# Optimization experiments

Hardware: AMD Instinct MI355X
Metric: run time of the kernel (lower is better)

The kernel has to match this reference:

```python
"""Hybrid bidirectional encoder trunk, two layers, applied with shared weights to two request batches.

Inputs: x_prompt (BATCH, SEQ, D_MODEL), x_sample (DEC_BATCH, DEC_SEQ, D_MODEL), plus per-layer weights.
Outputs: (y_prompt (BATCH, SEQ, D_MODEL), y_sample (DEC_BATCH, DEC_SEQ, D_MODEL)).
Even layers: one combined input projection split into bidirectional gated linear attention (GLA, chunked,
low-rank decay gates, 4 heads) and FNet Fourier mixing (4 channel groups), concatenated into one output projection.
Odd layers: grouped-query softmax attention with QK RMS-norm and 2-D axial rotary positions, 128-query blocks.
Every layer is followed by a SwiGLU FFN; all sub-layers are pre-RMSNorm residual.
"""
import jax, jax.numpy as jnp
from jax import lax
import numpy as np

D_MODEL = 1024
BATCH = 8
SEQ = 4096
DEPTH = 2
DEC_BATCH = 8
DEC_SEQ = 2048

GRID_W = 64
NORM_EPS = 1e-6
GLA_HEADS = 4
GLA_DK = 64
GLA_DV = 128
GLA_RANK = 16
GLA_GATE_NORM = 16.0
GLA_CHUNK = 64
FNET_GROUPS = 4
FNET_GW = 128
ATTN_HEADS = 8
KV_HEADS = 2
HEAD_DIM = 128
ROPE_THETA = 10000.0
Q_BLOCK = 128
FFN_HIDDEN = -(-8 * D_MODEL // (3 * 256)) * 256
AB_IN = 2 * GLA_HEADS * GLA_DK + 2 * GLA_HEADS * GLA_DV + 2 * GLA_RANK + FNET_GROUPS * FNET_GW
AB_OUT = GLA_HEADS * GLA_DV + FNET_GROUPS * FNET_GW
C_IN = (ATTN_HEADS + 2 * KV_HEADS) * HEAD_DIM


def rms_norm(x, gain):
    xf = x.astype(jnp.float32)
    y = xf * lax.rsqrt(jnp.mean(xf * xf, axis=-1, keepdims=True) + NORM_EPS)
    return (y * gain.astype(jnp.float32)).astype(x.dtype)


def gla_direction(q, k, v, g):
    b_, s_, h_, dk = q.shape
    dv = v.shape[-1]
    n = s_ // GLA_CHUNK
    qc = q.reshape(b_, n, GLA_CHUNK, h_, dk)
    kc = k.reshape(b_, n, GLA_CHUNK, h_, dk)
    vc = v.reshape(b_, n, GLA_CHUNK, h_, dv)
    gc = g.reshape(b_, n, GLA_CHUNK, h_, dk)
    bcum = jnp.cumsum(gc, axis=2)
    q_in = qc * jnp.exp(bcum)
    k_in = kc * jnp.exp(-bcum)
    lower = jnp.tril(jnp.ones((GLA_CHUNK, GLA_CHUNK), dtype=bool))
    att = jnp.where(lower, jnp.einsum('bnihd,bnjhd->bnhij', q_in, k_in), 0.0)
    o_intra = jnp.einsum('bnhij,bnjhe->bnihe', att, vc)
    b_last = bcum[:, :, -1]
    d_state = jnp.einsum('bnjhd,bnjhe->bnhde', kc * jnp.exp(b_last[:, :, None] - bcum), vc)

    def step(state, inp):
        ds, dec = inp
        return dec[..., None] * state + ds, state

    init = jnp.zeros((b_, h_, dk, dv), jnp.float32)
    _, s_prev = lax.scan(step, init, (jnp.moveaxis(d_state, 1, 0), jnp.moveaxis(jnp.exp(b_last), 1, 0)))
    s_prev = jnp.moveaxis(s_prev, 0, 1)
    o_inter = jnp.einsum('bnihd,bnhde->bnihe', q_in, s_prev)
    return (o_intra + o_inter).reshape(b_, s_, h_, dv)


def ab_mixer(x, norm_g, w_in, up_f, bias_f, up_b, bias_b, out_g, w_out):
    b_, s_, _ = x.shape
    f32 = jnp.float32
    h = rms_norm(x, norm_g)
    sizes = [GLA_HEADS * GLA_DK, GLA_HEADS * GLA_DK, GLA_HEADS * GLA_DV, GLA_HEADS * GLA_DV, GLA_RANK, GLA_RANK]
    cuts = [int(c) for c in np.cumsum(sizes)]
    q, k, v, r, lf, lb, f = jnp.split(h @ w_in, cuts, axis=-1)
    q = q.astype(f32).reshape(b_, s_, GLA_HEADS, GLA_DK) * (GLA_DK ** -0.5)
    k = k.astype(f32).reshape(b_, s_, GLA_HEADS, GLA_DK)
    v = v.astype(f32).reshape(b_, s_, GLA_HEADS, GLA_DV)
    g_f = (jax.nn.log_sigmoid(lf.astype(f32) @ up_f.astype(f32) + bias_f.astype(f32)) / GLA_GATE_NORM).reshape(b_, s_, GLA_HEADS, GLA_DK)
    g_b = (jax.nn.log_sigmoid(lb.astype(f32) @ up_b.astype(f32) + bias_b.astype(f32)) / GLA_GATE_NORM).reshape(b_, s_, GLA_HEADS, GLA_DK)
    o_f = gla_direction(q, k, v, g_f)
    o_b = jnp.flip(gla_direction(jnp.flip(q, 1), jnp.flip(k, 1), jnp.flip(v, 1), jnp.flip(g_b, 1)), 1)
    o = rms_norm(o_f + o_b, out_g).reshape(b_, s_, GLA_HEADS * GLA_DV) * jax.nn.silu(r.astype(f32))
    fg = f.astype(f32).reshape(b_, s_, FNET_GROUPS, FNET_GW)
    fo = jnp.real(jnp.fft.fft2(fg, axes=(1, 3), norm='ortho')).reshape(b_, s_, FNET_GROUPS * FNET_GW)
    mixed = jnp.concatenate([o, fo], axis=-1).astype(x.dtype) @ w_out
    return x + mixed


def axial_angles(s_):
    rows = s_ // GRID_W
    row_idx = jnp.repeat(jnp.arange(rows), GRID_W).astype(jnp.float32)
    col_idx = jnp.tile(jnp.arange(GRID_W), rows).astype(jnp.float32)
    half = HEAD_DIM // 2
    inv = ROPE_THETA ** (-jnp.arange(0, half, 2, dtype=jnp.float32) / half)
    return row_idx[:, None] * inv[None, :], col_idx[:, None] * inv[None, :]


def rope_rotate(x, ang):
    m = ang.shape[-1]
    x1, x2 = x[..., :m], x[..., m:]
    c = jnp.cos(ang)[:, None, :]
    s = jnp.sin(ang)[:, None, :]
    return jnp.concatenate([x1 * c - x2 * s, x2 * c + x1 * s], axis=-1)


def apply_axial_rope(x, ang_row, ang_col):
    half = HEAD_DIM // 2
    xf = x.astype(jnp.float32)
    out = jnp.concatenate([rope_rotate(xf[..., :half], ang_row), rope_rotate(xf[..., half:], ang_col)], axis=-1)
    return out.astype(x.dtype)


def c_mixer(x, norm_g, w_in, qn_g, kn_g, w_out):
    b_, s_, _ = x.shape
    h = rms_norm(x, norm_g)
    q, k, v = jnp.split(h @ w_in, [ATTN_HEADS * HEAD_DIM, (ATTN_HEADS + KV_HEADS) * HEAD_DIM], axis=-1)
    q = rms_norm(q.reshape(b_, s_, ATTN_HEADS, HEAD_DIM), qn_g)
    k = rms_norm(k.reshape(b_, s_, KV_HEADS, HEAD_DIM), kn_g)
    v = v.reshape(b_, s_, KV_HEADS, HEAD_DIM)
    ang_row, ang_col = axial_angles(s_)
    q = apply_axial_rope(q, ang_row, ang_col)
    k = apply_axial_rope(k, ang_row, ang_col)
    group = ATTN_HEADS // KV_HEADS
    nblk = s_ // Q_BLOCK
    qb = jnp.moveaxis(q.reshape(b_, nblk, Q_BLOCK, KV_HEADS, group, HEAD_DIM), 1, 0)
    scale = HEAD_DIM ** -0.5

    def block(qblk):
        sc = jnp.einsum('bqkgd,bskd->bkgqs', qblk, k).astype(jnp.float32) * scale
        pr = jax.nn.softmax(sc, axis=-1).astype(v.dtype)
        return jnp.einsum('bkgqs,bskd->bqkgd', pr, v)

    o = lax.map(block, qb)
    o = jnp.moveaxis(o, 0, 1).reshape(b_, s_, ATTN_HEADS * HEAD_DIM)
    return x + o @ w_out


def swiglu_ffn(x, norm_g, w_gate, w_up, w_down):
    h = rms_norm(x, norm_g)
    return x + (jax.nn.silu(h @ w_gate) * (h @ w_up)) @ w_down


def trunk(x, ab_norm, ab_w_in, gla_up_f, gla_bias_f, gla_up_b, gla_bias_b, gla_out_norm, ab_w_out,
          c_norm, c_w_in, c_q_norm, c_k_norm, c_w_out, ffn_norm, ffn_w_gate, ffn_w_up, ffn_w_down):
    for i in range(DEPTH):
        j = i // 2
        if i % 2 == 0:
            x = ab_mixer(x, ab_norm[j], ab_w_in[j], gla_up_f[j], gla_bias_f[j], gla_up_b[j], gla_bias_b[j],
                         gla_out_norm[j], ab_w_out[j])
        else:
            x = c_mixer(x, c_norm[j], c_w_in[j], c_q_norm[j], c_k_norm[j], c_w_out[j])
        x = swiglu_ffn(x, ffn_norm[i], ffn_w_gate[i], ffn_w_up[i], ffn_w_down[i])
    return x


def setup_inputs(seed: int = 0) -> dict:
    key = jax.random.key(seed)
    ks = jax.random.split(key, 24)
    ne = (DEPTH + 1) // 2
    no = DEPTH // 2
    f32 = jnp.float32

    def nrm(k, shape, scale):
        return jax.random.normal(k, shape, f32) * scale

    def gain(k, shape):
        return 1.0 + 0.01 * jax.random.normal(k, shape, f32)

    return {
        'x_prompt': nrm(ks[0], (BATCH, SEQ, D_MODEL), 1.0),
        'x_sample': nrm(ks[1], (DEC_BATCH, DEC_SEQ, D_MODEL), 1.0),
        'ab_norm': gain(ks[2], (ne, D_MODEL)),
        'ab_w_in': nrm(ks[3], (ne, D_MODEL, AB_IN), D_MODEL ** -0.5),
        'gla_up_f': nrm(ks[4], (ne, GLA_RANK, GLA_HEADS * GLA_DK), GLA_RANK ** -0.5),
        'gla_bias_f': nrm(ks[5], (ne, GLA_HEADS * GLA_DK), 0.1),
        'gla_up_b': nrm(ks[6], (ne, GLA_RANK, GLA_HEADS * GLA_DK), GLA_RANK ** -0.5),
        'gla_bias_b': nrm(ks[7], (ne, GLA_HEADS * GLA_DK), 0.1),
        'gla_out_norm': gain(ks[8], (ne, GLA_DV)),
        'ab_w_out': nrm(ks[9], (ne, AB_OUT, D_MODEL), AB_OUT ** -0.5),
        'c_norm': gain(ks[10], (no, D_MODEL)),
        'c_w_in': nrm(ks[11], (no, D_MODEL, C_IN), D_MODEL ** -0.5),
        'c_q_norm': gain(ks[12], (no, HEAD_DIM)),
        'c_k_norm': gain(ks[13], (no, HEAD_DIM)),
        'c_w_out': nrm(ks[14], (no, ATTN_HEADS * HEAD_DIM, D_MODEL), (ATTN_HEADS * HEAD_DIM) ** -0.5),
        'ffn_norm': gain(ks[15], (DEPTH, D_MODEL)),
        'ffn_w_gate': nrm(ks[16], (DEPTH, D_MODEL, FFN_HIDDEN), D_MODEL ** -0.5),
        'ffn_w_up': nrm(ks[17], (DEPTH, D_MODEL, FFN_HIDDEN), D_MODEL ** -0.5),
        'ffn_w_down': nrm(ks[18], (DEPTH, FFN_HIDDEN, D_MODEL), FFN_HIDDEN ** -0.5),
    }


def reference(x_prompt, x_sample, ab_norm, ab_w_in, gla_up_f, gla_bias_f, gla_up_b, gla_bias_b, gla_out_norm,
              ab_w_out, c_norm, c_w_in, c_q_norm, c_k_norm, c_w_out, ffn_norm, ffn_w_gate, ffn_w_up, ffn_w_down):
    y_prompt = trunk(x_prompt, ab_norm, ab_w_in, gla_up_f, gla_bias_f, gla_up_b, gla_bias_b, gla_out_norm, ab_w_out,
                     c_norm, c_w_in, c_q_norm, c_k_norm, c_w_out, ffn_norm, ffn_w_gate, ffn_w_up, ffn_w_down)
    y_sample = trunk(x_sample, ab_norm, ab_w_in, gla_up_f, gla_bias_f, gla_up_b, gla_bias_b, gla_out_norm, ab_w_out,
                     c_norm, c_w_in, c_q_norm, c_k_norm, c_w_out, ffn_norm, ffn_w_gate, ffn_w_up, ffn_w_down)
    return (y_prompt, y_sample)
```

## Files before the change

### kernel.hip

```cpp
#include <hip/hip_runtime.h>
#include <hip/hip_cooperative_groups.h>
#include <cstdio>
#include <cstdint>
namespace cg = cooperative_groups;
#define DEVI __device__ __forceinline__
namespace pg8 {
#define PG8_LAS __attribute__((address_space(3)))
typedef unsigned short bf16_t;
typedef short bf16x8 __attribute__((ext_vector_type(8)));
typedef float f32x4 __attribute__((ext_vector_type(4)));
typedef unsigned u32x4 __attribute__((ext_vector_type(4)));
constexpr int BM = 256, BK = 64, HALF = 128, HTB = HALF * BK * 2  , STAGE_BYTES = 8 * HTB, NXCD = 8, WGM = 8;

__host__ __device__ __forceinline__ int lds_byte(int r, int c) { const int st = (r >> 4) * 2 + (c >> 5), rr = r & 15, cc = c & 31, ob = rr * 64 + cc * 2; return st * 1024 + (ob ^ (((ob >> 9) & 1) << 5)); }
__host__ __device__ __forceinline__ void stage_rc(int b, int& R, int& C) { const int st = b / 1024, sb = b % 1024, swz = sb ^ (((sb >> 9) & 1) << 5); R = (st >> 1) * 16 + swz / 64; C = (st & 1) * 32 + (swz % 64) / 2; }
__host__ __device__ __forceinline__ int perm32(int rho) { const int n = rho >> 4, i = rho & 15; return 8 * (i >> 2) + 4 * n + (i & 3); }

struct Unit { int pm, pn; };
struct Gemm { const bf16_t* A; const bf16_t* Bt; int M, N, K; };

struct StaticOrder {
    int nM, nN, nwg, G, c;
    __host__ __device__ void init(int M, int N, int G_, int c_) { nM = M / BM; nN = N / BM; nwg = nM * nN; G = G_; c = c_; }
    __host__ __device__ bool next(int i, Unit& u) const {
// ... 170 lines not shown
constexpr size_t WS_END = WS_BIG + 264 * MiB;
constexpr size_t OUT_YTPC = 0, OUT_YTPS = 32 * MiB, OUT_YTSC = 64 * MiB, OUT_YTSS = 80 * MiB, OUT_DST = 96 * MiB;

DEVI float bf2f(bf16_t x) { return __uint_as_float(((unsigned)x) << 16); }
DEVI unsigned pk2(float lo, float hi) { f32x2_t v = {lo, hi}; bf16x2_t b = __builtin_convertvector(v, bf16x2_t); return __builtin_bit_cast(unsigned, b); }
DEVI bf16_t f2bf(float f) { return (bf16_t)(pk2(f, 0.f) & 0xffffu); }
DEVI u32x4 pk8(f32x4 a, f32x4 b) { u32x4 w; w.x = pk2(a[0], a[1]); w.y = pk2(a[2], a[3]); w.z = pk2(b[0], b[1]); w.w = pk2(b[2], b[3]); return w; }
DEVI float wave_sum(float v) {
#pragma unroll
    for (int o = 1; o < 64; o <<= 1) v += __shfl_xor(v, o);
    return v;
}
DEVI float logsig(float z) { return fminf(z, 0.f) - __logf(1.f + __expf(-fabsf(z))); }
DEVI float silu(float z) { return z * __builtin_amdgcn_rcpf(1.f + __expf(-z)); }

enum { EM_AB1, EM_AB1T, EM_FNETP, EM_FNETS, EM_RESIN, EM_RES, EM_GLU, EM_QKV };
template <int MODE, bool NEXT = false> struct Epi {
    static constexpr bool PERM = true, AFTER_DRAIN = false;
    bf16_t* O0; bf16_t* O1; bf16_t* O2; float* F0; const float* X0; const float* X1; const float* B0; const float* B1;
    const float* SQI; float* SQO; bf16_t* XBN; const float* GN;
    DEVI float rstd_of(int row) const { return rsqrtf(SQI[row] * (1.f / 1024.f) + EPS); }
    DEVI void operator()(const f32x4 (&acc)[2][2][4][2], const pg8::Unit& u, int wr, int wc, int fr, int fq) const {
        const int rbase = u.pm * 256 + wr * 64 + fr, cb = wc * 32 + 8 * fq;
        f32x4 ga[2][2];
        if constexpr (NEXT) {
#pragma unroll
            for (int bj = 0; bj < 2; ++bj) { ga[bj][0] = *(const f32x4*)(GN + u.pn * 256 + bj * 128 + cb); ga[bj][1] = *(const f32x4*)(GN + u.pn * 256 + bj * 128 + cb + 4); } }
        if constexpr (MODE == EM_AB1T) {
#pragma unroll
            for (int bj = 0; bj < 2; ++bj) { const f32x4 s0 = *(const f32x4*)(SQI + u.pn * 256 + bj * 128 + cb), s1 = *(const f32x4*)(SQI + u.pn * 256 + bj * 128 + cb + 4);
// ... 62 lines not shown
                                *(u32x4*)(XBN + (size_t)row * 1024 + u.pn * 256 + c) = pk8(x0 * ga[bj][0], x1 * ga[bj][1]); }
                        } else if constexpr (MODE == EM_QKV) {
                            bf16_t* dst;
                            if (u.pn < 4) dst = O0 + (size_t)row * 1024 + u.pn * 256 + c;
                            else if (u.pn == 4) dst = O1 + (size_t)row * 256 + c;
                            else dst = O2 + (size_t)row * 256 + c;
                            *(u32x4*)dst = pk8(v0, v1);
                        }
                    }
                    if constexpr (NEXT) { ssq += __shfl_xor(ssq, 16); ssq += __shfl_xor(ssq, 32); if (fq == 0) atomicAdd(SQO + row, ssq); }
                }
            }
    }
};

DEVI void p_fold(const float* win, const float* upf, const float* upb, float* FF, float* FG, float* tab, int gw, int NGW, int lane) {
    if (threadIdx.x < 128) tab[threadIdx.x] = cospif((float)threadIdx.x * (1.f / 64.f));
    __syncthreads();
    for (int it = gw; it < 1024 * 16; it += NGW) {
        const int k = it >> 4, cb = it & 15, cc = cb * 64 + lane, part = cc >> 9, g = (cc >> 7) & 3, l = cc & 127;
        const float* wr = win + (size_t)k * 2080 + 1568 + g * 128;
        const int sh = part ? 96 : 0;
        float acc = 0.f;
#pragma unroll 8
        for (int w = 0; w < 128; ++w) acc += wr[w] * tab[(w * l + sh) & 127];
        FF[(size_t)k * 1024 + cc] = acc;
    }
    for (int it = gw; it < 1024 * 8; it += NGW) {
        const int k = it >> 3, nb = it & 7, n = nb * 64 + lane, dir = n >> 8, nn = n & 255;
        const float* wr = win + (size_t)k * 2080 + 1536 + dir * 16;
        const float* up = dir ? upb : upf;
        float acc = 0.f;
#pragma unroll
        for (int r = 0; r < 16; ++r) acc += wr[r] * up[r * 256 + nn];
        FG[(size_t)k * 512 + n] = acc;
    }
    __syncthreads();
}
DEVI void p_dft(bf16_t* C, bf16_t* Sn, int S, int logS, int gt, int NGT) {
    const int lri = logS - 3;
    const long total = (long)(S / 2) << lri;
    const float nrm = rsqrtf((float)S * 128.f), xs = 2.f / (float)S;
    for (long it = gt; it < 2 * total; it += NGT) {
        const int part = it >= total; const long i2 = part ? it - total : it;
        const int k = (int)(i2 >> lri), s0 = (int)(i2 & ((1 << lri) - 1)) * 8;
        float v[8];
#pragma unroll
        for (int j = 0; j < 8; ++j) { const int idx = (k * (s0 + j)) & (S - 1); const float x = (float)idx * xs; v[j] = (part ? sinpif(x) : cospif(x)) * nrm; }
        u32x4 w; w.x = pk2(v[0], v[1]); w.y = pk2(v[2], v[3]); w.z = pk2(v[4], v[5]); w.w = pk2(v[6], v[7]);
        *(u32x4*)((part ? Sn : C) + (size_t)k * S + s0) = w;
    }
}
DEVI void p_fcombine(const bf16_t* PC, const bf16_t* PS, bf16_t* MIX, int tokbase, int S, int logSH, int gt, int NGT) {
    const int total = 8 << (logSH + 6);
    for (int it = gt; it < total; it += NGT) {
        const int ch = it & 63, k = (it >> 6) & ((1 << logSH) - 1), b = it >> (6 + logSH);
        const u32x4 pc = *(const u32x4*)(PC + ((size_t)(b << logSH) + k) * 512 + ch * 8), ps = *(const u32x4*)(PS + ((size_t)(b << logSH) + k) * 512 + ch * 8);
        u32x4 lo, hi;
#pragma unroll
        for (int j = 0; j < 4; ++j) { const float c0 = __uint_as_float(pc[j] << 16), c1 = __uint_as_float(pc[j] & 0xffff0000u), s0 = __uint_as_float(ps[j] << 16), s1 = __uint_as_float(ps[j] & 0xffff0000u);
            lo[j] = pk2(c0 - s0, c1 - s1); hi[j] = pk2(c0 + s0, c1 + s1); }
        *(u32x4*)(MIX + (size_t)(tokbase + b * S + k) * 1024 + 512 + ch * 8) = lo;
        if (k) *(u32x4*)(MIX + (size_t)(tokbase + b * S + S - k) * 1024 + 512 + ch * 8) = hi;
    }
}
DEVI void p_fmid(const bf16_t* YC, bf16_t* MIX, int tokbase, int S, int gw, int NGW, int lane) {
    const float nrm = rsqrtf((float)S * 128.f);
    for (int r = gw; r < 4096; r += NGW) {
        const bf16_t* row = YC + (size_t)r * S; float acc = 0.f;
        for (int s0 = lane * 8; s0 < S; s0 += 512) { const u32x4 w = *(const u32x4*)(row + s0);
#pragma unroll
            for (int j = 0; j < 4; ++j) acc += __uint_as_float(w[j] << 16) - __uint_as_float(w[j] & 0xffff0000u); }
        acc = wave_sum(acc);
        if (lane == 0) MIX[(size_t)(tokbase + (r >> 9) * S + S / 2) * 1024 + 512 + (r & 511)] = f2bf(acc * nrm);
    }
}
DEVI void p_norm(const float* src0, const float* src1, const float* gain, bf16_t* H, float* SQ, int gw, int NGW, int lane) {
    f32x4 gv[4];
// ... 27 lines not shown
    const int kb = r / nblk, nb = r - kb * nblk, n0 = nb * 32;
    int d0 = drow + n0;
    if (MAP == 1) d0 = (n0 >> 7) * 256 + (n0 & 127);
    if (MAP == 2) d0 = (n0 >> 7) * 256 + 128 + (n0 & 127);
    tr_item(W, ld, col0, WT, K, d0, scale, scr, kb * 64, n0, lane);
    return true;
}

constexpr int GP = 144;
constexpr int L_QF = 0, L_QB = 9216, L_KF = 18432, L_KB = 27648, L_VT = 36864, L_ATF = 55296, L_ATB = 64512, L_SPF = 73728, L_SPB = 92160, L_SEG = 110592;
constexpr int L_KDF = 0, L_KDB = 9216;
DEVI int crow(int r, int hi) { return (r & 3) + 8 * (r >> 2) + 4 * hi; }
DEVI bf16x8 ldf(const unsigned char* base, int row, int ks, int hi) { return *(const bf16x8*)(base + row * GP + ks * 32 + hi * 16); }

#define LBAR() do { asm volatile("s_waitcnt lgkmcnt(0)" ::: "memory"); __builtin_amdgcn_s_barrier(); asm volatile("" ::: "memory"); } while (0)
struct GlaLd { float gf[8], gb[8]; bf16_t qh[8], kh[8], vh[16]; u32x4 sp[4]; u32x4 r0, r1; };
template <bool FULL> DEVI void gla_load(GlaLd& L, int item, const bf16_t* QKVR, const float* G, const bf16_t* DST, int tid) {
    const int n = item >> 2, h = item & 3, tok0 = n * 64, d = tid & 63, sg = tid >> 6, e = tid & 127, s4 = tid >> 7;
#pragma unroll
    for (int i = 0; i < 8; ++i) { const float* p = G + (size_t)(tok0 + 8 * sg + i) * 512 + h * 64 + d; L.gf[i] = p[0]; L.gb[i] = p[256]; }
#pragma unroll
    for (int i = 0; i < 8; ++i) { const bf16_t* tr = QKVR + (size_t)(tok0 + 8 * sg + i) * 1536 + h * 64 + d; if (FULL) L.qh[i] = tr[0]; L.kh[i] = tr[256]; }
#pragma unroll
    for (int i = 0; i < 16; ++i) L.vh[i] = QKVR[(size_t)(tok0 + 16 * s4 + i) * 1536 + 512 + h * 128 + e];
    if (FULL) {
#pragma unroll
        for (int p = 0; p < 2; ++p) { const int row = (tid >> 3) + 64 * p, c = tid & 7;
            L.sp[2 * p] = *(const u32x4*)(DST + (size_t)(item * 2) * 8192 + row * 64 + c * 8); L.sp[2 * p + 1] = *(const u32x4*)(DST + (size_t)(item * 2 + 1) * 8192 + row * 64 + c * 8); }
        const int i = tid >> 3, s8 = tid & 7; const bf16_t* rp = QKVR + (size_t)(tok0 + i) * 1536 + 1024 + h * 128 + 16 * s8;
        L.r0 = *(const u32x4*)rp; L.r1 = *(const u32x4*)(rp + 8);
    }
}
DEVI void gla_prefix(const GlaLd& L, float* SEG, int tid, float (&bF)[8], float (&bB)[8], float& totF, float& totB) {
    const int d = tid & 63, sg = tid >> 6;
    bF[0] = L.gf[0];
#pragma unroll
    for (int i = 1; i < 8; ++i) bF[i] = bF[i - 1] + L.gf[i];
    bB[7] = L.gb[7];
#pragma unroll
    for (int i = 6; i >= 0; --i) bB[i] = bB[i + 1] + L.gb[i];
    SEG[sg * 64 + d] = bF[7]; SEG[512 + sg * 64 + d] = bB[0];
    LBAR();
    float offF = 0.f, offB = 0.f; totF = 0.f; totB = 0.f;
#pragma unroll
    for (int s = 0; s < 8; ++s) { const float a = SEG[s * 64 + d], b = SEG[512 + s * 64 + d]; totF += a; totB += b; if (s < sg) offF += a; if (s > sg) offB += b; }
#pragma unroll
// ... 26 lines not shown
      for (int ks = 0; ks < 4; ++ks) { const bf16x8 b = ldf(lds + L_VT, 32 * et + r32, ks, hi), a0 = ldf(KD, r32, ks, hi), a1 = ldf(KD, 32 + r32, ks, hi);
          c0 = __builtin_amdgcn_mfma_f32_32x32x16_bf16(a0, b, c0, 0, 0, 0); c1 = __builtin_amdgcn_mfma_f32_32x32x16_bf16(a1, b, c1, 0, 0, 0); }
      bf16_t* dst = DST + (size_t)(item * 2 + dir) * 8192 + (32 * et + r32) * 64 + 4 * hi;
#pragma unroll
      for (int q = 0; q < 4; ++q) { u32x2 w0 = {pk2(c0[4 * q], c0[4 * q + 1]), pk2(c0[4 * q + 2], c0[4 * q + 3])}, w1 = {pk2(c1[4 * q], c1[4 * q + 1]), pk2(c1[4 * q + 2], c1[4 * q + 3])};
          *(u32x2*)(dst + 8 * q) = w0; *(u32x2*)(dst + 32 + 8 * q) = w1; } }
    LBAR();
}
DEVI void p_scan(bf16_t* DST, const float* DEC, int gt) {
    const int combo = gt >> 10, el = gt & 1023, e = el >> 3, d0 = (el & 7) * 8;
    const int seq = combo >> 3, h = (combo >> 1) & 3, dir = combo & 1;
    const int nch = seq < 8 ? 64 : 32, n0 = seq < 8 ? seq * 64 : 512 + (seq - 8) * 32;
    float S[8];
#pragma unroll
    for (int j = 0; j < 8; ++j) S[j] = 0.f;
    for (int st0 = 0; st0 < nch; st0 += 4) {
        u32x4 ds[4]; f32x4 dc0[4], dc1[4];
#pragma unroll
        for (int u = 0; u < 4; ++u) { const int n = dir ? nch - 1 - (st0 + u) : st0 + u; const size_t item = (size_t)((n0 + n) * 4 + h) * 2 + dir;
            ds[u] = *(const u32x4*)(DST + item * 8192 + e * 64 + d0); dc0[u] = *(const f32x4*)(DEC + item * 64 + d0); dc1[u] = *(const f32x4*)(DEC + item * 64 + d0 + 4); }
#pragma unroll
        for (int u = 0; u < 4; ++u) { const int n = dir ? nch - 1 - (st0 + u) : st0 + u; const size_t item = (size_t)((n0 + n) * 4 + h) * 2 + dir;
            u32x4 w = {pk2(S[0], S[1]), pk2(S[2], S[3]), pk2(S[4], S[5]), pk2(S[6], S[7])};
            *(u32x4*)(DST + item * 8192 + e * 64 + d0) = w;
            S[0] = dc0[u][0] * S[0] + __uint_as_float(ds[u][0] << 16); S[1] = dc0[u][1] * S[1] + __uint_as_float(ds[u][0] & 0xffff0000u);
            S[2] = dc0[u][2] * S[2] + __uint_as_float(ds[u][1] << 16); S[3] = dc0[u][3] * S[3] + __uint_as_float(ds[u][1] & 0xffff0000u);
            S[4] = dc1[u][0] * S[4] + __uint_as_float(ds[u][2] << 16); S[5] = dc1[u][1] * S[5] + __uint_as_float(ds[u][2] & 0xffff0000u);
            S[6] = dc1[u][2] * S[6] + __uint_as_float(ds[u][3] << 16); S[7] = dc1[u][3] * S[7] + __uint_as_float(ds[u][3] & 0xffff0000u); }
    }
}
DEVI void gla_c_item(const GlaLd& L, int item, const float* outg, bf16_t* MIX, unsigned char* lds, int tid, int wave, int lane) {
    const int n = item >> 2, h = item & 3, tok0 = n * 64, d = tid & 63, sg = tid >> 6, r32 = lane & 31, hi = lane >> 5;
    float bF[8], bB[8], totF, totB;
    gla_prefix(L, (float*)(lds + L_SEG), tid, bF, bB, totF, totB);
    bf16_t* QF = (bf16_t*)(lds + L_QF); bf16_t* QB = (bf16_t*)(lds + L_QB); bf16_t* KF = (bf16_t*)(lds + L_KF); bf16_t* KB = (bf16_t*)(lds + L_KB);
#pragma unroll
    for (int i = 0; i < 8; ++i) { const float qv = bf2f(L.qh[i]), kv = bf2f(L.kh[i]);
        const int o = (8 * sg + i) * (GP / 2) + d;
        QF[o] = f2bf(qv * __expf(bF[i])); KF[o] = f2bf(kv * __expf(-bF[i])); QB[o] = f2bf(qv * __expf(bB[i])); KB[o] = f2bf(kv * __expf(-bB[i])); }
    gla_stage_vt(L, lds + L_VT, tid);
#pragma unroll
    for (int p = 0; p < 2; ++p) { const int row = (tid >> 3) + 64 * p, c = tid & 7;
        *(u32x4*)(lds + L_SPF + row * GP + c * 16) = L.sp[2 * p]; *(u32x4*)(lds + L_SPB + row * GP + c * 16) = L.sp[2 * p + 1]; }
    LBAR();
    { const int dir = wave >> 2, it = (wave >> 1) & 1, jt = wave & 1;
      const unsigned char* Qd = lds + (dir ? L_QB : L_QF); const unsigned char* Kd = lds + (dir ? L_KB : L_KF);
      f32x16 c = {};
#pragma unroll
      for (int ks = 0; ks < 4; ++ks) c = __builtin_amdgcn_mfma_f32_32x32x16_bf16(ldf(Qd, 32 * it + r32, ks, hi), ldf(Kd, 32 * jt + r32, ks, hi), c, 0, 0, 0);
      bf16_t* AT = (bf16_t*)(lds + (dir ? L_ATB : L_ATF));
      const int j = 32 * jt + r32;
#pragma unroll
      for (int r = 0; r < 16; ++r) { const int i = 32 * it + crow(r, hi); const bool keep = dir ? (j >= i) : (j <= i); AT[i * (GP / 2) + j] = f2bf(keep ? c[r] : 0.f); } }
    LBAR();
    { const int it = wave >> 2, et = wave & 3;
      f32x16 o = {};
#pragma unroll
      for (int dir = 0; dir < 2; ++dir) {
// ... 2 lines not shown
          for (int ks = 0; ks < 4; ++ks) o = __builtin_amdgcn_mfma_f32_32x32x16_bf16(ldf(AT, 32 * it + r32, ks, hi), ldf(lds + L_VT, 32 * et + r32, ks, hi), o, 0, 0, 0);
#pragma unroll
          for (int ks = 0; ks < 4; ++ks) o = __builtin_amdgcn_mfma_f32_32x32x16_bf16(ldf(Qd, 32 * it + r32, ks, hi), ldf(SPd, 32 * et + r32, ks, hi), o, 0, 0, 0); }
      LBAR();
      float* OB = (float*)lds;
#pragma unroll
      for (int r = 0; r < 16; ++r) OB[(32 * it + crow(r, hi)) * 132 + 32 * et + r32] = o[r]; }
    LBAR();
    { const int i = tid >> 3, s8 = tid & 7; const float* OB = (const float*)lds + i * 132 + 16 * s8;
      f32x4 v[4]; float ss = 0.f;
#pragma unroll
      for (int q = 0; q < 4; ++q) { v[q] = *(const f32x4*)(OB + 4 * q); ss += (v[q].x * v[q].x + v[q].y * v[q].y) + (v[q].z * v[q].z + v[q].w * v[q].w); }
      ss += __shfl_xor(ss, 1); ss += __shfl_xor(ss, 2); ss += __shfl_xor(ss, 4);
      const float rstd = rsqrtf(ss * (1.f / 128.f) + EPS);
      const int tok = tok0 + i;
      const u32x4 r0 = L.r0, r1 = L.r1;
      float y[16];
#pragma unroll
      for (int q = 0; q < 4; ++q) { const f32x4 g = *(const f32x4*)(outg + 16 * s8 + 4 * q);
          const unsigned w0 = q < 2 ? r0[2 * q] : r1[2 * (q - 2)], w1 = q < 2 ? r0[2 * q + 1] : r1[2 * (q - 2) + 1];
          y[4 * q + 0] = v[q].x * rstd * g.x * silu(__uint_as_float(w0 << 16)); y[4 * q + 1] = v[q].y * rstd * g.y * silu(__uint_as_float(w0 & 0xffff0000u));
          y[4 * q + 2] = v[q].z * rstd * g.z * silu(__uint_as_float(w1 << 16)); y[4 * q + 3] = v[q].w * rstd * g.w * silu(__uint_as_float(w1 & 0xffff0000u)); }
      u32x4 a = {pk2(y[0], y[1]), pk2(y[2], y[3]), pk2(y[4], y[5]), pk2(y[6], y[7])}, b = {pk2(y[8], y[9]), pk2(y[10], y[11]), pk2(y[12], y[13]), pk2(y[14], y[15])};
      bf16_t* mp = MIX + (size_t)tok * 1024 + h * 128 + 16 * s8;
      *(u32x4*)mp = a; *(u32x4*)(mp + 8) = b; }
    LBAR();
}

DEVI void p_qkrope(bf16_t* Q, bf16_t* K, const float* qg, const float* kg, const float2* rope, int gw, int NGW, int lane) {
    const int i = lane & 31, hh = lane >> 5;
    float gq[4], gk[4];
#pragma unroll
    for (int j = 0; j < 4; ++j) { gq[j] = qg[32 * j + i]; gk[j] = kg[32 * j + i]; }
    for (int t = gw; t < TT; t += NGW) {
        const int s = t < TP ? (t & 4095) : ((t - TP) & 2047);
        const float2 rr = rope[(s >> 6) * 32 + i], rc = rope[(s & 63) * 32 + i];
#pragma unroll
        for (int p = 0; p < 5; ++p) {
            const int slot = 2 * p + hh;
            bf16_t* base = slot < 8 ? Q + (size_t)t * 1024 + slot * 128 : K + (size_t)t * 256 + (slot - 8) * 128;
            float x[4]; float ss = 0.f;
#pragma unroll
            for (int j = 0; j < 4; ++j) { x[j] = bf2f(base[32 * j + i]); ss += x[j] * x[j]; }
            ss += __shfl_xor(ss, 1); ss += __shfl_xor(ss, 2); ss += __shfl_xor(ss, 4); ss += __shfl_xor(ss, 8); ss += __shfl_xor(ss, 16);
            const float rstd = rsqrtf(ss * (1.f / 128.f) + EPS);
#pragma unroll
            for (int j = 0; j < 4; ++j) x[j] *= rstd * (slot < 8 ? gq[j] : gk[j]);
            base[i] = f2bf(x[0] * rr.x - x[1] * rr.y); base[32 + i] = f2bf(x[1] * rr.x + x[0] * rr.y);
            base[64 + i] = f2bf(x[2] * rc.x - x[3] * rc.y); base[96 + i] = f2bf(x[3] * rc.x + x[2] * rc.y);
        }
    }
}
namespace attn {
using bf16 = unsigned short;
constexpr int   D = 128, NW = 8, QBLK = 32, KVBLK = 64;
constexpr float SCALE = 0.088388347648318440f;
constexpr float THR = 8.f;
constexpr int SDEPTH = 2;
constexpr int LDQ = 1024, LDK = 256, LDO = 1024;
constexpr size_t SHM_V = KVBLK * D * 2, SHM_K = KVBLK * D * 2, SHM_ATTN = 2 * SHM_V + 2 * SHM_K + NW * 64 * 4;
using bf16x8 = __attribute__((ext_vector_type(8))) short;
using s16x4  = __attribute__((ext_vector_type(4))) short;
using f32x16 = __attribute__((ext_vector_type(16))) float;
using f32x8  = __attribute__((ext_vector_type(8))) float;
using u32x4  = __attribute__((ext_vector_type(4))) unsigned;
// ... 246 lines not shown
            Epi<EM_RES, true> E{nullptr, nullptr, nullptr, out, nullptr, nullptr, nullptr, nullptr, nullptr, SSQP(2), (bf16_t*)(ws + WS_XBB), ap->in[10]};
            pg8::gemm_phase<Epi<EM_RES, true>, pg8::StaticOrder, true, true>(lds3, g, S, E);
        } else {
            Epi<EM_RES> E{nullptr, nullptr, nullptr, out, nullptr, nullptr, nullptr, nullptr, nullptr, nullptr, nullptr, nullptr};
            pg8::gemm_phase<Epi<EM_RES>, pg8::StaticOrder, true, true>(lds3, g, S, E); } } }
}

__global__ void __launch_bounds__(512, 2) mega_fwd(Args a_unused) {
    extern __shared__ __attribute__((aligned(16))) unsigned char lds[];
    LAS3 unsigned char* lds3 = (LAS3 unsigned char*)lds;
    { if (threadIdx.x < 32) ((LAS3 unsigned*)(lds3 + MISC_OFF))[threadIdx.x] = 0u;
      __syncthreads();
      CArgsP ap0 = (CArgsP)__builtin_amdgcn_kernarg_segment_ptr();
      (void)xcd_barrier_post((unsigned*)(ap0->ws + WS_CTL) + CW_BAR, (volatile LAS3 unsigned*)(lds3 + MISC_OFF)); }
    { PHASE_VARS
      REP(0) if (PH(0)) p_fold(ap->in[3], ap->in[4], ap->in[6], (float*)(ws + WS_FOLDF), (float*)(ws + WS_FOLDG), (float*)lds, gw, NGW, lane);
      REP(0) if (PH(1)) { p_dft((bf16_t*)(ws + WS_C4), (bf16_t*)(ws + WS_S4), 4096, 12, gt, NGT); p_dft((bf16_t*)(ws + WS_C2), (bf16_t*)(ws + WS_S2), 2048, 11, gt, NGT); }
      if (gt < 2048) { const int idx = gt >> 5, i = gt & 31; const float inv = powf(10000.f, -(float)(2 * i) * (1.f / 64.f)); const float ang = (float)idx * inv;
          ((float2*)(ws + WS_ROPE))[gt] = make_float2((float)cos((double)ang), (float)sin((double)ang)); }
      for (int i = gt; i < 3 * TT; i += NGT) SSQP(1)[i] = 0.f;
      REP(0) if (PH(2)) p_norm(ap->in[0], ap->in[1], ap->in[2], (bf16_t*)(ws + WS_XBB), SSQP(0), gw, NGW, lane); }
    GRID_SYNC_CG();
    { PHASE_VARS
      REP(3) if (PH(3)) { float* scr = (float*)(lds + wave * 16384);
      const float* win = ap->in[3];
      for (int it = gw; it < 11776; it += NGW) { int r = it;
          if (tr_mat<0>(r, win, 2080, 0, 1024, 256, (bf16_t*)(ws + WS_W_AB1), 0, 0.125f, scr, lane)) continue;
          if (tr_mat<0>(r, win, 2080, 256, 1024, 1280, (bf16_t*)(ws + WS_W_AB1), 256, 1.f, scr, lane)) continue;
          if (tr_mat<0>(r, (const float*)(ws + WS_FOLDG), 512, 0, 1024, 512, (bf16_t*)(ws + WS_W_AB1), 1536, 1.f, scr, lane)) continue;
          if (tr_mat<0>(r, (const float*)(ws + WS_FOLDF), 1024, 0, 1024, 1024, (bf16_t*)(ws + WS_W_FT), 0, 1.f, scr, lane)) continue;
          if (tr_mat<0>(r, ap->in[9], 1024, 0, 1024, 1024, (bf16_t*)(ws + WS_W_ABO), 0, 1.f, scr, lane)) continue;
          if (tr_mat<1>(r, ap->in[16], FFH, 0, 1024, FFH, (bf16_t*)(ws + WS_W_GU0), 0, 1.f, scr, lane)) continue;
          if (tr_mat<2>(r, ap->in[17], FFH, 0, 1024, FFH, (bf16_t*)(ws + WS_W_GU0), 0, 1.f, scr, lane)) continue;
          if (tr_mat<0>(r, ap->in[18], 1024, 0, FFH, 1024, (bf16_t*)(ws + WS_W_D0), 0, 1.f, scr, lane)) continue;
          if (tr_mat<0>(r, ap->in[11], 1536, 0, 1024, 1536, (bf16_t*)(ws + WS_W_QKV), 0, 1.f, scr, lane)) continue;
          if (tr_mat<0>(r, ap->in[14], 1024, 0, 1024, 1024, (bf16_t*)(ws + WS_W_CO), 0, 1.f, scr, lane)) continue;
          if (tr_mat<1>(r, ap->in[16] + (size_t)1024 * FFH, FFH, 0, 1024, FFH, (bf16_t*)(ws + WS_W_GU1), 0, 1.f, scr, lane)) continue;
          if (tr_mat<2>(r, ap->in[17] + (size_t)1024 * FFH, FFH, 0, 1024, FFH, (bf16_t*)(ws + WS_W_GU1), 0, 1.f, scr, lane)) continue;
          if (tr_mat<0>(r, ap->in[18] + (size_t)1024 * FFH, 1024, 0, FFH, 1024, (bf16_t*)(ws + WS_W_D1), 0, 1.f, scr, lane)) continue;
      } } }
    GRID_SYNC();
    { PHASE_VARS
      REP(4) if (PH(4)) { pg8::Gemm g{(const bf16_t*)(ws + WS_XBB), (const bf16_t*)(ws + WS_W_AB1), TT, 2048, 1024}; pg8::StaticOrder S; S.init(TT, 2048, G, bx);
        Epi<EM_AB1> E{(bf16_t*)(ws + WS_QKVR), nullptr, nullptr, (float*)(ws + WS_G), nullptr, nullptr, ap->in[5], ap->in[7], SSQP(0), nullptr, nullptr, nullptr};
        pg8::gemm_phase<Epi<EM_AB1>, pg8::StaticOrder, true, true>(lds3, g, S, E); } }
    { PHASE_VARS
      REP(5) if (PH(5)) { pg8::Gemm g{(const bf16_t*)(ws + WS_W_FT), (const bf16_t*)(ws + WS_XBB), 1024, TT, 1024}; pg8::StaticOrder S; S.init(1024, TT, G, bx);
        Epi<EM_AB1T> E{(bf16_t*)((unsigned char*)out + OUT_YTPC), (bf16_t*)((unsigned char*)out + OUT_YTSC), nullptr, nullptr, nullptr, nullptr, nullptr, nullptr, SSQP(0), nullptr, nullptr, nullptr};
        pg8::gemm_phase<Epi<EM_AB1T>, pg8::StaticOrder, true, true>(lds3, g, S, E); } }
    GRID_SYNC();
    { PHASE_VARS
      REP(6) if (PH(6)) { pg8::Gemm g{(const bf16_t*)(ws + WS_C4), (const bf16_t*)((unsigned char*)out + OUT_YTPC), 2048, 4096, 4096}; pg8::StaticOrder S; S.init(2048, 4096, G, bx);
        Epi<EM_FNETP> E{(bf16_t*)(ws + WS_PCP), nullptr, nullptr, nullptr, nullptr, nullptr, nullptr, nullptr, nullptr, nullptr, nullptr, nullptr};
        pg8::gemm_phase<Epi<EM_FNETP>, pg8::StaticOrder, true, true>(lds3, g, S, E); } }
    { PHASE_VARS
      REP(6) if (PH(6)) { pg8::Gemm g{(const bf16_t*)(ws + WS_S4), (const bf16_t*)((unsigned char*)out + OUT_YTPS), 2048, 4096, 4096}; pg8::StaticOrder S; S.init(2048, 4096, G, (bx + G / 2) % G);
        Epi<EM_FNETP> E{(bf16_t*)(ws + WS_PSP), nullptr, nullptr, nullptr, nullptr, nullptr, nullptr, nullptr, nullptr, nullptr, nullptr, nullptr};
        pg8::gemm_phase<Epi<EM_FNETP>, pg8::StaticOrder, true, true>(lds3, g, S, E); } }
    { PHASE_VARS
      REP(6) if (PH(7)) { pg8::Gemm g{(const bf16_t*)(ws + WS_C2), (const bf16_t*)((unsigned char*)out + OUT_YTSC), 1024, 4096, 2048}; pg8::StaticOrder S; S.init(1024, 4096, G, (bx + G / 2) % G);
// ... 12 lines not shown
            gla_load<false>(B, nx, QKVR, Gb, DST, tid);
            gla_a_item(A, item, DST, DEC, lds, tid, wave, lane); A = B; } } }
    GRID_SYNC();
    { PHASE_VARS
      if (PH(9)) for (int g2 = gt; g2 < 131072; g2 += NGT) p_scan((bf16_t*)((unsigned char*)out + OUT_DST), (const float*)(ws + WS_DEC), g2);
      p_fcombine((const bf16_t*)(ws + WS_PCP), (const bf16_t*)(ws + WS_PSP), H, 0, 4096, 11, gt, NGT);
      p_fcombine((const bf16_t*)(ws + WS_PCS), (const bf16_t*)(ws + WS_PSS), H, TP, 2048, 10, gt, NGT);
      p_fmid((const bf16_t*)((unsigned char*)out + OUT_YTPC), H, 0, 4096, gw, NGW, lane);
      p_fmid((const bf16_t*)((unsigned char*)out + OUT_YTSC), H, TP, 2048, gw, NGW, lane); }
    GRID_SYNC();
    { PHASE_VARS
      REP(10) if (PH(10)) { const bf16_t* QKVR = (const bf16_t*)(ws + WS_QKVR); const float* Gb = (const float*)(ws + WS_G); const bf16_t* DST = (const bf16_t*)((unsigned char*)out + OUT_DST);
        GlaLd A; gla_load<true>(A, bx, QKVR, Gb, DST, tid);
        for (int item = bx; item < 3072; item += G) { GlaLd B; const int nx = item + G < 3072 ? item + G : item;
            gla_load<true>(B, nx, QKVR, Gb, DST, tid);
            gla_c_item(A, item, ap->in[8], H, lds, tid, wave, lane); A = B; } } }
    GRID_SYNC();
    { PHASE_VARS
      if (PH(11)) { pg8::Gemm g{H, (const bf16_t*)(ws + WS_W_ABO), TT, 1024, 1024}; pg8::StaticOrder S; S.init(TT, 1024, G, bx);
        Epi<EM_RESIN, true> E{nullptr, nullptr, nullptr, out, ap->in[0], ap->in[1], nullptr, nullptr, nullptr, SSQP(1), (bf16_t*)(ws + WS_XBA), ap->in[15]};
        pg8::gemm_phase<Epi<EM_RESIN, true>, pg8::StaticOrder, true, true>(lds3, g, S, E); } }
    GRID_SYNC();
    ffn_block<0>(lds3);
    GRID_SYNC();
    { PHASE_VARS
      if (PH(13)) { pg8::Gemm g{(const bf16_t*)(ws + WS_XBB), (const bf16_t*)(ws + WS_W_QKV), TT, 1536, 1024}; pg8::StaticOrder S; S.init(TT, 1536, G, bx);
        Epi<EM_QKV> E{(bf16_t*)(ws + WS_Q), (bf16_t*)(ws + WS_K), (bf16_t*)(ws + WS_V), nullptr, nullptr, nullptr, nullptr, nullptr, SSQP(2), nullptr, nullptr, nullptr};
        pg8::gemm_phase<Epi<EM_QKV>, pg8::StaticOrder, true, true>(lds3, g, S, E); } }
    GRID_SYNC();
    { PHASE_VARS
      if (PH(14)) p_qkrope((bf16_t*)(ws + WS_Q), (bf16_t*)(ws + WS_K), ap->in[12], ap->in[13], (const float2*)(ws + WS_ROPE), gw, NGW, lane); }
// ... 43 lines not shown
```

Baseline: 3.979 ms.

## Fold weights directly to bf16 transposed layout, batch loads, rotate GEMM tile order

The folded FNet/gate weights are now written straight into their transposed bf16 destination, which drops the fp32 intermediates and two transpose passes. A grid-wide sync becomes a block-level sync. Several memory-bound loops (fcombine, the GLA state scan, QK-norm with rope) are unrolled to batch loads ahead of compute. GLA state and residual-gate prefetches move out of the double-buffered load struct into the item function, and the first GEMM uses a rotated column order to spread concurrent tiles. The weaker sync relies on phase 3 not depending on phase-0 outputs from other blocks, and the strided scattered bf16 stores in the fold may be slower than the old transpose.

New measurement: 3.917 ms. Within noise of the previous version (-1.6%).

```diff
diff --git a/kernel.hip b/kernel.hip
--- a/kernel.hip
+++ b/kernel.hip
@@ -208,6 +208,10 @@
 DEVI float logsig(float z) { return fminf(z, 0.f) - __logf(1.f + __expf(-fabsf(z))); }
 DEVI float silu(float z) { return z * __builtin_amdgcn_rcpf(1.f + __expf(-z)); }
 
+struct RotOrder { pg8::StaticOrder S;
+    DEVI bool next(int i, pg8::Unit& u) const { if (!S.next(i, u)) return false; u.pn = (u.pn + ((u.pm >> 3) % 3)) & 7; return true; }
+    DEVI void a_ready(const pg8::Unit&) const {}
+    DEVI void done(const pg8::Unit&) const {} };
 enum { EM_AB1, EM_AB1T, EM_FNETP, EM_FNETS, EM_RESIN, EM_RES, EM_GLU, EM_QKV };
 template <int MODE, bool NEXT = false> struct Epi {
     static constexpr bool PERM = true, AFTER_DRAIN = false;
@@ -300,7 +304,7 @@
     }
 };
 
-DEVI void p_fold(const float* win, const float* upf, const float* upb, float* FF, float* FG, float* tab, int gw, int NGW, int lane) {
+DEVI void p_fold(const float* win, const float* upf, const float* upb, bf16_t* WFT, bf16_t* WG, float* tab, int gw, int NGW, int lane) {
     if (threadIdx.x < 128) tab[threadIdx.x] = cospif((float)threadIdx.x * (1.f / 64.f));
     __syncthreads();
     for (int it = gw; it < 1024 * 16; it += NGW) {
@@ -310,7 +314,7 @@
         float acc = 0.f;
 #pragma unroll 8
         for (int w = 0; w < 128; ++w) acc += wr[w] * tab[(w * l + sh) & 127];
-        FF[(size_t)k * 1024 + cc] = acc;
+        WFT[(size_t)cc * 1024 + k] = f2bf(acc);
     }
     for (int it = gw; it < 1024 * 8; it += NGW) {
         const int k = it >> 3, nb = it & 7, n = nb * 64 + lane, dir = n >> 8, nn = n & 255;
@@ -319,7 +323,7 @@
         float acc = 0.f;
 #pragma unroll
         for (int r = 0; r < 16; ++r) acc += wr[r] * up[r * 256 + nn];
-        FG[(size_t)k * 512 + n] = acc;
+        WG[(size_t)n * 1024 + k] = f2bf(acc);
     }
     __syncthreads();
 }
@@ -339,15 +343,19 @@
 }
 DEVI void p_fcombine(const bf16_t* PC, const bf16_t* PS, bf16_t* MIX, int tokbase, int S, int logSH, int gt, int NGT) {
     const int total = 8 << (logSH + 6);
-    for (int it = gt; it < total; it += NGT) {
-        const int ch = it & 63, k = (it >> 6) & ((1 << logSH) - 1), b = it >> (6 + logSH);
-        const u32x4 pc = *(const u32x4*)(PC + ((size_t)(b << logSH) + k) * 512 + ch * 8), ps = *(const u32x4*)(PS + ((size_t)(b << logSH) + k) * 512 + ch * 8);
-        u32x4 lo, hi;
-#pragma unroll
-        for (int j = 0; j < 4; ++j) { const float c0 = __uint_as_float(pc[j] << 16), c1 = __uint_as_float(pc[j] & 0xffff0000u), s0 = __uint_as_float(ps[j] << 16), s1 = __uint_as_float(ps[j] & 0xffff0000u);
-            lo[j] = pk2(c0 - s0, c1 - s1); hi[j] = pk2(c0 + s0, c1 + s1); }
-        *(u32x4*)(MIX + (size_t)(tokbase + b * S + k) * 1024 + 512 + ch * 8) = lo;
-        if (k) *(u32x4*)(MIX + (size_t)(tokbase + b * S + S - k) * 1024 + 512 + ch * 8) = hi;
+    for (int it0 = gt; it0 < total; it0 += 4 * NGT) {
+        u32x4 pc[4], ps[4];
+#pragma unroll
+        for (int u = 0; u < 4; ++u) { const int it = it0 + u * NGT, ch = it & 63, k = (it >> 6) & ((1 << logSH) - 1), b = it >> (6 + logSH);
+            pc[u] = *(const u32x4*)(PC + ((size_t)(b << logSH) + k) * 512 + ch * 8); ps[u] = *(const u32x4*)(PS + ((size_t)(b << logSH) + k) * 512 + ch * 8); }
+#pragma unroll
+        for (int u = 0; u < 4; ++u) { const int it = it0 + u * NGT, ch = it & 63, k = (it >> 6) & ((1 << logSH) - 1), b = it >> (6 + logSH);
+            u32x4 lo, hi;
+#pragma unroll
+            for (int j = 0; j < 4; ++j) { const float c0 = __uint_as_float(pc[u][j] << 16), c1 = __uint_as_float(pc[u][j] & 0xffff0000u), s0 = __uint_as_float(ps[u][j] << 16), s1 = __uint_as_float(ps[u][j] & 0xffff0000u);
+                lo[j] = pk2(c0 - s0, c1 - s1); hi[j] = pk2(c0 + s0, c1 + s1); }
+            *(u32x4*)(MIX + (size_t)(tokbase + b * S + k) * 1024 + 512 + ch * 8) = lo;
+            if (k) *(u32x4*)(MIX + (size_t)(tokbase + b * S + S - k) * 1024 + 512 + ch * 8) = hi; }
     }
 }
 DEVI void p_fmid(const bf16_t* YC, bf16_t* MIX, int tokbase, int S, int gw, int NGW, int lane) {
@@ -405,7 +413,7 @@
 DEVI bf16x8 ldf(const unsigned char* base, int row, int ks, int hi) { return *(const bf16x8*)(base + row * GP + ks * 32 + hi * 16); }
 
 #define LBAR() do { asm volatile("s_waitcnt lgkmcnt(0)" ::: "memory"); __builtin_amdgcn_s_barrier(); asm volatile("" ::: "memory"); } while (0)
-struct GlaLd { float gf[8], gb[8]; bf16_t qh[8], kh[8], vh[16]; u32x4 sp[4]; u32x4 r0, r1; };
+struct GlaLd { float gf[8], gb[8]; bf16_t qh[8], kh[8], vh[16]; };
 template <bool FULL> DEVI void gla_load(GlaLd& L, int item, const bf16_t* QKVR, const float* G, const bf16_t* DST, int tid) {
     const int n = item >> 2, h = item & 3, tok0 = n * 64, d = tid & 63, sg = tid >> 6, e = tid & 127, s4 = tid >> 7;
 #pragma unroll
@@ -414,13 +422,6 @@
     for (int i = 0; i < 8; ++i) { const bf16_t* tr = QKVR + (size_t)(tok0 + 8 * sg + i) * 1536 + h * 64 + d; if (FULL) L.qh[i] = tr[0]; L.kh[i] = tr[256]; }
 #pragma unroll
     for (int i = 0; i < 16; ++i) L.vh[i] = QKVR[(size_t)(tok0 + 16 * s4 + i) * 1536 + 512 + h * 128 + e];
-    if (FULL) {
-#pragma unroll
-        for (int p = 0; p < 2; ++p) { const int row = (tid >> 3) + 64 * p, c = tid & 7;
-            L.sp[2 * p] = *(const u32x4*)(DST + (size_t)(item * 2) * 8192 + row * 64 + c * 8); L.sp[2 * p + 1] = *(const u32x4*)(DST + (size_t)(item * 2 + 1) * 8192 + row * 64 + c * 8); }
-        const int i = tid >> 3, s8 = tid & 7; const bf16_t* rp = QKVR + (size_t)(tok0 + i) * 1536 + 1024 + h * 128 + 16 * s8;
-        L.r0 = *(const u32x4*)rp; L.r1 = *(const u32x4*)(rp + 8);
-    }
 }
 DEVI void gla_prefix(const GlaLd& L, float* SEG, int tid, float (&bF)[8], float (&bB)[8], float& totF, float& totB) {
     const int d = tid & 63, sg = tid >> 6;
@@ -477,13 +478,13 @@
     float S[8];
 #pragma unroll
     for (int j = 0; j < 8; ++j) S[j] = 0.f;
-    for (int st0 = 0; st0 < nch; st0 += 4) {
-        u32x4 ds[4]; f32x4 dc0[4], dc1[4];
-#pragma unroll
-        for (int u = 0; u < 4; ++u) { const int n = dir ? nch - 1 - (st0 + u) : st0 + u; const size_t item = (size_t)((n0 + n) * 4 + h) * 2 + dir;
+    for (int st0 = 0; st0 < nch; st0 += 8) {
+        u32x4 ds[8]; f32x4 dc0[8], dc1[8];
+#pragma unroll
+        for (int u = 0; u < 8; ++u) { const int n = dir ? nch - 1 - (st0 + u) : st0 + u; const size_t item = (size_t)((n0 + n) * 4 + h) * 2 + dir;
             ds[u] = *(const u32x4*)(DST + item * 8192 + e * 64 + d0); dc0[u] = *(const f32x4*)(DEC + item * 64 + d0); dc1[u] = *(const f32x4*)(DEC + item * 64 + d0 + 4); }
 #pragma unroll
-        for (int u = 0; u < 4; ++u) { const int n = dir ? nch - 1 - (st0 + u) : st0 + u; const size_t item = (size_t)((n0 + n) * 4 + h) * 2 + dir;
+        for (int u = 0; u < 8; ++u) { const int n = dir ? nch - 1 - (st0 + u) : st0 + u; const size_t item = (size_t)((n0 + n) * 4 + h) * 2 + dir;
             u32x4 w = {pk2(S[0], S[1]), pk2(S[2], S[3]), pk2(S[4], S[5]), pk2(S[6], S[7])};
             *(u32x4*)(DST + item * 8192 + e * 64 + d0) = w;
             S[0] = dc0[u][0] * S[0] + __uint_as_float(ds[u][0] << 16); S[1] = dc0[u][1] * S[1] + __uint_as_float(ds[u][0] & 0xffff0000u);
@@ -492,8 +493,13 @@
             S[6] = dc1[u][2] * S[6] + __uint_as_float(ds[u][3] << 16); S[7] = dc1[u][3] * S[7] + __uint_as_float(ds[u][3] & 0xffff0000u); }
     }
 }
-DEVI void gla_c_item(const GlaLd& L, int item, const float* outg, bf16_t* MIX, unsigned char* lds, int tid, int wave, int lane) {
+DEVI void gla_c_item(const GlaLd& L, int item, const bf16_t* QKVR, const bf16_t* DST, const float* outg, bf16_t* MIX, unsigned char* lds, int tid, int wave, int lane) {
     const int n = item >> 2, h = item & 3, tok0 = n * 64, d = tid & 63, sg = tid >> 6, r32 = lane & 31, hi = lane >> 5;
+    u32x4 sp[4], rg0, rg1;
+#pragma unroll
+    for (int p = 0; p < 2; ++p) { const int row = (tid >> 3) + 64 * p, c = tid & 7;
+        sp[2 * p] = *(const u32x4*)(DST + (size_t)(item * 2) * 8192 + row * 64 + c * 8); sp[2 * p + 1] = *(const u32x4*)(DST + (size_t)(item * 2 + 1) * 8192 + row * 64 + c * 8); }
+    { const bf16_t* rp = QKVR + (size_t)(tok0 + (tid >> 3)) * 1536 + 1024 + h * 128 + 16 * (tid & 7); rg0 = *(const u32x4*)rp; rg1 = *(const u32x4*)(rp + 8); }
     float bF[8], bB[8], totF, totB;
     gla_prefix(L, (float*)(lds + L_SEG), tid, bF, bB, totF, totB);
     bf16_t* QF = (bf16_t*)(lds + L_QF); bf16_t* QB = (bf16_t*)(lds + L_QB); bf16_t* KF = (bf16_t*)(lds + L_KF); bf16_t* KB = (bf16_t*)(lds + L_KB);
@@ -504,7 +510,7 @@
     gla_stage_vt(L, lds + L_VT, tid);
 #pragma unroll
     for (int p = 0; p < 2; ++p) { const int row = (tid >> 3) + 64 * p, c = tid & 7;
-        *(u32x4*)(lds + L_SPF + row * GP + c * 16) = L.sp[2 * p]; *(u32x4*)(lds + L_SPB + row * GP + c * 16) = L.sp[2 * p + 1]; }
+        *(u32x4*)(lds + L_SPF + row * GP + c * 16) = sp[2 * p]; *(u32x4*)(lds + L_SPB + row * GP + c * 16) = sp[2 * p + 1]; }
     LBAR();
     { const int dir = wave >> 2, it = (wave >> 1) & 1, jt = wave & 1;
       const unsigned char* Qd = lds + (dir ? L_QB : L_QF); const unsigned char* Kd = lds + (dir ? L_KB : L_KF);
@@ -537,7 +543,7 @@
       ss += __shfl_xor(ss, 1); ss += __shfl_xor(ss, 2); ss += __shfl_xor(ss, 4);
       const float rstd = rsqrtf(ss * (1.f / 128.f) + EPS);
       const int tok = tok0 + i;
-      const u32x4 r0 = L.r0, r1 = L.r1;
+      const u32x4 r0 = rg0, r1 = rg1;
       float y[16];
 #pragma unroll
       for (int q = 0; q < 4; ++q) { const f32x4 g = *(const f32x4*)(outg + 16 * s8 + 4 * q);
@@ -555,23 +561,32 @@
     float gq[4], gk[4];
 #pragma unroll
     for (int j = 0; j < 4; ++j) { gq[j] = qg[32 * j + i]; gk[j] = kg[32 * j + i]; }
-    for (int t = gw; t < TT; t += NGW) {
-        const int s = t < TP ? (t & 4095) : ((t - TP) & 2047);
-        const float2 rr = rope[(s >> 6) * 32 + i], rc = rope[(s & 63) * 32 + i];
-#pragma unroll
-        for (int p = 0; p < 5; ++p) {
-            const int slot = 2 * p + hh;
-            bf16_t* base = slot < 8 ? Q + (size_t)t * 1024 + slot * 128 : K + (size_t)t * 256 + (slot - 8) * 128;
-            float x[4]; float ss = 0.f;
-#pragma unroll
-            for (int j = 0; j < 4; ++j) { x[j] = bf2f(base[32 * j + i]); ss += x[j] * x[j]; }
-            ss += __shfl_xor(ss, 1); ss += __shfl_xor(ss, 2); ss += __shfl_xor(ss, 4); ss += __shfl_xor(ss, 8); ss += __shfl_xor(ss, 16);
-            const float rstd = rsqrtf(ss * (1.f / 128.f) + EPS);
-#pragma unroll
-            for (int j = 0; j < 4; ++j) x[j] *= rstd * (slot < 8 ? gq[j] : gk[j]);
-            base[i] = f2bf(x[0] * rr.x - x[1] * rr.y); base[32 + i] = f2bf(x[1] * rr.x + x[0] * rr.y);
-            base[64 + i] = f2bf(x[2] * rc.x - x[3] * rc.y); base[96 + i] = f2bf(x[3] * rc.x + x[2] * rc.y);
-        }
+    for (int t0 = gw * 4; t0 < TT; t0 += NGW * 4) {
+        bf16_t xr[4][5][4]; float2 rr[4], rc[4];
+#pragma unroll
+        for (int u = 0; u < 4; ++u) { const int t = t0 + u, s = t < TP ? (t & 4095) : ((t - TP) & 2047);
+            rr[u] = rope[(s >> 6) * 32 + i]; rc[u] = rope[(s & 63) * 32 + i];
+#pragma unroll
+            for (int p = 0; p < 5; ++p) { const int slot = 2 * p + hh;
+                const bf16_t* base = slot < 8 ? Q + (size_t)t * 1024 + slot * 128 : K + (size_t)t * 256 + (slot - 8) * 128;
+#pragma unroll
+                for (int j = 0; j < 4; ++j) xr[u][p][j] = base[32 * j + i]; } }
+#pragma unroll
+        for (int u = 0; u < 4; ++u) { const int t = t0 + u;
+#pragma unroll
+            for (int p = 0; p < 5; ++p) {
+                const int slot = 2 * p + hh;
+                bf16_t* base = slot < 8 ? Q + (size_t)t * 1024 + slot * 128 : K + (size_t)t * 256 + (slot - 8) * 128;
+                float x[4]; float ss = 0.f;
+#pragma unroll
+                for (int j = 0; j < 4; ++j) { x[j] = bf2f(xr[u][p][j]); ss += x[j] * x[j]; }
+                ss += __shfl_xor(ss, 1); ss += __shfl_xor(ss, 2); ss += __shfl_xor(ss, 4); ss += __shfl_xor(ss, 8); ss += __shfl_xor(ss, 16);
+                const float rstd = rsqrtf(ss * (1.f / 128.f) + EPS);
+#pragma unroll
+                for (int j = 0; j < 4; ++j) x[j] *= rstd * (slot < 8 ? gq[j] : gk[j]);
+                base[i] = f2bf(x[0] * rr[u].x - x[1] * rr[u].y); base[32 + i] = f2bf(x[1] * rr[u].x + x[0] * rr[u].y);
+                base[64 + i] = f2bf(x[2] * rc[u].x - x[3] * rc[u].y); base[96 + i] = f2bf(x[3] * rc[u].x + x[2] * rc[u].y);
+            } }
     }
 }
 namespace attn {
@@ -848,21 +863,19 @@
       CArgsP ap0 = (CArgsP)__builtin_amdgcn_kernarg_segment_ptr();
       (void)xcd_barrier_post((unsigned*)(ap0->ws + WS_CTL) + CW_BAR, (volatile LAS3 unsigned*)(lds3 + MISC_OFF)); }
     { PHASE_VARS
-      REP(0) if (PH(0)) p_fold(ap->in[3], ap->in[4], ap->in[6], (float*)(ws + WS_FOLDF), (float*)(ws + WS_FOLDG), (float*)lds, gw, NGW, lane);
+      REP(0) if (PH(0)) p_fold(ap->in[3], ap->in[4], ap->in[6], (bf16_t*)(ws + WS_W_FT), (bf16_t*)(ws + WS_W_AB1) + (size_t)1536 * 1024, (float*)lds, gw, NGW, lane);
       REP(0) if (PH(1)) { p_dft((bf16_t*)(ws + WS_C4), (bf16_t*)(ws + WS_S4), 4096, 12, gt, NGT); p_dft((bf16_t*)(ws + WS_C2), (bf16_t*)(ws + WS_S2), 2048, 11, gt, NGT); }
       if (gt < 2048) { const int idx = gt >> 5, i = gt & 31; const float inv = powf(10000.f, -(float)(2 * i) * (1.f / 64.f)); const float ang = (float)idx * inv;
           ((float2*)(ws + WS_ROPE))[gt] = make_float2((float)cos((double)ang), (float)sin((double)ang)); }
       for (int i = gt; i < 3 * TT; i += NGT) SSQP(1)[i] = 0.f;
       REP(0) if (PH(2)) p_norm(ap->in[0], ap->in[1], ap->in[2], (bf16_t*)(ws + WS_XBB), SSQP(0), gw, NGW, lane); }
-    GRID_SYNC_CG();
+    __syncthreads();
     { PHASE_VARS
       REP(3) if (PH(3)) { float* scr = (float*)(lds + wave * 16384);
       const float* win = ap->in[3];
-      for (int it = gw; it < 11776; it += NGW) { int r = it;
+      for (int it = gw; it < 11008; it += NGW) { int r = it;
           if (tr_mat<0>(r, win, 2080, 0, 1024, 256, (bf16_t*)(ws + WS_W_AB1), 0, 0.125f, scr, lane)) continue;
           if (tr_mat<0>(r, win, 2080, 256, 1024, 1280, (bf16_t*)(ws + WS_W_AB1), 256, 1.f, scr, lane)) continue;
-          if (tr_mat<0>(r, (const float*)(ws + WS_FOLDG), 512, 0, 1024, 512, (bf16_t*)(ws + WS_W_AB1), 1536, 1.f, scr, lane)) continue;
-          if (tr_mat<0>(r, (const float*)(ws + WS_FOLDF), 1024, 0, 1024, 1024, (bf16_t*)(ws + WS_W_FT), 0, 1.f, scr, lane)) continue;
           if (tr_mat<0>(r, ap->in[9], 1024, 0, 1024, 1024, (bf16_t*)(ws + WS_W_ABO), 0, 1.f, scr, lane)) continue;
           if (tr_mat<1>(r, ap->in[16], FFH, 0, 1024, FFH, (bf16_t*)(ws + WS_W_GU0), 0, 1.f, scr, lane)) continue;
           if (tr_mat<2>(r, ap->in[17], FFH, 0, 1024, FFH, (bf16_t*)(ws + WS_W_GU0), 0, 1.f, scr, lane)) continue;
@@ -873,11 +886,11 @@
           if (tr_mat<2>(r, ap->in[17] + (size_t)1024 * FFH, FFH, 0, 1024, FFH, (bf16_t*)(ws + WS_W_GU1), 0, 1.f, scr, lane)) continue;
           if (tr_mat<0>(r, ap->in[18] + (size_t)1024 * FFH, 1024, 0, FFH, 1024, (bf16_t*)(ws + WS_W_D1), 0, 1.f, scr, lane)) continue;
       } } }
-    GRID_SYNC();
-    { PHASE_VARS
-      REP(4) if (PH(4)) { pg8::Gemm g{(const bf16_t*)(ws + WS_XBB), (const bf16_t*)(ws + WS_W_AB1), TT, 2048, 1024}; pg8::StaticOrder S; S.init(TT, 2048, G, bx);
+    GRID_SYNC_CG();
+    { PHASE_VARS
+      REP(4) if (PH(4)) { pg8::Gemm g{(const bf16_t*)(ws + WS_XBB), (const bf16_t*)(ws + WS_W_AB1), TT, 2048, 1024}; RotOrder S; S.S.init(TT, 2048, G, bx);
         Epi<EM_AB1> E{(bf16_t*)(ws + WS_QKVR), nullptr, nullptr, (float*)(ws + WS_G), nullptr, nullptr, ap->in[5], ap->in[7], SSQP(0), nullptr, nullptr, nullptr};
-        pg8::gemm_phase<Epi<EM_AB1>, pg8::StaticOrder, true, true>(lds3, g, S, E); } }
+        pg8::gemm_phase<Epi<EM_AB1>, RotOrder, true, true>(lds3, g, S, E); } }
     { PHASE_VARS
       REP(5) if (PH(5)) { pg8::Gemm g{(const bf16_t*)(ws + WS_W_FT), (const bf16_t*)(ws + WS_XBB), 1024, TT, 1024}; pg8::StaticOrder S; S.init(1024, TT, G, bx);
         Epi<EM_AB1T> E{(bf16_t*)((unsigned char*)out + OUT_YTPC), (bf16_t*)((unsigned char*)out + OUT_YTSC), nullptr, nullptr, nullptr, nullptr, nullptr, nullptr, SSQP(0), nullptr, nullptr, nullptr};
@@ -920,7 +933,7 @@
         GlaLd A; gla_load<true>(A, bx, QKVR, Gb, DST, tid);
         for (int item = bx; item < 3072; item += G) { GlaLd B; const int nx = item + G < 3072 ? item + G : item;
             gla_load<true>(B, nx, QKVR, Gb, DST, tid);
-            gla_c_item(A, item, ap->in[8], H, lds, tid, wave, lane); A = B; } } }
+            gla_c_item(A, item, QKVR, DST, ap->in[8], H, lds, tid, wave, lane); A = B; } } }
     GRID_SYNC();
     { PHASE_VARS
       if (PH(11)) { pg8::Gemm g{H, (const bf16_t*)(ws + WS_W_ABO), TT, 1024, 1024}; pg8::StaticOrder S; S.init(TT, 1024, G, bx);
```
